# Kernel tuning notes

Hardware: AMD Instinct MI355X
Metric: run time of the kernel (lower is better)

## Reference

```python
"""Hybrid streaming-encoder residual block (1 layer).

Parallel token mixers on one RMS-normalised input, merged by per-channel sigmoid gates:
  A: chunked gMLP spatial gating. u * (W_s v + b) over blocks of 128 positions, with a
     chunk-causal (64-frame chunk) lower-block-triangular W_s per channel group.
  B: Griffin recurrent branch. Width-4 causal depthwise conv, then RG-LRU, times a GELU gate.
Then a dense SwiGLU channel mixer and a Gemma-3n style gated per-layer input embedding.
Every sub-layer uses sandwich RMSNorm.

Inputs:  x (BATCH, SEQ, D_MODEL), p (DEPTH, BATCH, SEQ, 256), per-layer weights stacked on DEPTH.
Output:  (BATCH, SEQ, D_MODEL)
"""
import jax, jax.numpy as jnp
from jax import lax

D_MODEL = 1024
BATCH = 8
SEQ = 8192
DEPTH = 1

CHUNK = 64
GMLP_BLOCK = 128
GMLP_WIDTH = D_MODEL
GMLP_GROUPS = 8
GMLP_GROUP_DIM = GMLP_WIDTH // GMLP_GROUPS
LRU_WIDTH = D_MODEL
LRU_HEADS = 16
LRU_HEAD_DIM = LRU_WIDTH // LRU_HEADS
CONV_WIDTH = 4
LRU_C = 8.0
D_FF = ((-(-8 * D_MODEL // 3) + 255) // 256) * 256
PLE_DIM = 256
EPS = 1e-6
SPLITS = (GMLP_WIDTH, 2 * GMLP_WIDTH, 2 * GMLP_WIDTH + LRU_WIDTH,
          2 * GMLP_WIDTH + 2 * LRU_WIDTH, 2 * GMLP_WIDTH + 2 * LRU_WIDTH + D_MODEL)
IN_COLS = 2 * GMLP_WIDTH + 2 * LRU_WIDTH + 2 * D_MODEL


def rms_norm(x, g):
    xf = x.astype(jnp.float32)
    y = xf * lax.rsqrt(jnp.mean(xf * xf, axis=-1, keepdims=True) + EPS)
    return (y * g.astype(jnp.float32)).astype(x.dtype)


def layer_norm(x, g, b):
    xf = x.astype(jnp.float32)
    mu = jnp.mean(xf, axis=-1, keepdims=True)
    var = jnp.mean(jnp.square(xf - mu), axis=-1, keepdims=True)
    y = (xf - mu) * lax.rsqrt(var + EPS)
    return (y * g.astype(jnp.float32) + b.astype(jnp.float32)).astype(x.dtype)


def gmlp_spatial_gate(u, v, ln_g, ln_b, w_s, b_s):
    bsz, seq, _ = v.shape
    n_blk = seq // GMLP_BLOCK
    v = layer_norm(v, ln_g, ln_b)
    vb = v.reshape(bsz, n_blk, GMLP_BLOCK, GMLP_GROUPS, GMLP_GROUP_DIM)
    chunk_id = jnp.arange(GMLP_BLOCK) // CHUNK
    mask = chunk_id[None, :] <= chunk_id[:, None]
    w = jnp.where(mask[None], w_s, jnp.zeros_like(w_s))
    mixed = jnp.einsum('gij,bnjgc->bnigc', w, vb) + b_s.T[None, None, :, :, None]
    return u * mixed.reshape(bsz, seq, GMLP_WIDTH)


def causal_depthwise_conv(x, w, b):
    c = x.shape[-1]
    y = lax.conv_general_dilated(
        x, w[:, None, :].astype(x.dtype), window_strides=(1,),
        padding=[(CONV_WIDTH - 1, 0)],
        dimension_numbers=('NWC', 'WIO', 'NWC'), feature_group_count=c)
    return y + b


def block_diag_linear(x, w, b):
    bsz, seq, _ = x.shape
    xh = x.reshape(bsz, seq, LRU_HEADS, LRU_HEAD_DIM)
    y = jnp.einsum('bshi,hij->bshj', xh, w).reshape(bsz, seq, LRU_WIDTH)
    return y + b


def rg_lru(x, w_r, b_r, w_i, b_i, lam):
    r = jax.nn.sigmoid(block_diag_linear(x, w_r, b_r).astype(jnp.float32))
    i = jax.nn.sigmoid(block_diag_linear(x, w_i, b_i).astype(jnp.float32))
    log_a = -LRU_C * r * jax.nn.softplus(-lam.astype(jnp.float32))
    a = jnp.exp(log_a)
    gated_x = jnp.sqrt(-jnp.expm1(2.0 * log_a)) * (i * x.astype(jnp.float32))

    def combine(left, right):
        a1, h1 = left
        a2, h2 = right
        return a1 * a2, a2 * h1 + h2

    _, h = lax.associative_scan(combine, (a, gated_x), axis=1)
    return h.astype(x.dtype)


def setup_inputs(seed: int = 0) -> dict:
    key = jax.random.key(seed)
    ks = iter(jax.random.split(key, 40))

    def nrm(shape, fan_in):
        return jax.random.normal(next(ks), shape, jnp.float32) * (fan_in ** -0.5)

    def gain(shape):
        return 1.0 + 0.05 * jax.random.normal(next(ks), shape, jnp.float32)

    def bias(shape, scale=0.02):
        return scale * jax.random.normal(next(ks), shape, jnp.float32)

    L = DEPTH
    x = jax.random.normal(next(ks), (BATCH, SEQ, D_MODEL), jnp.float32)
    p = jax.random.normal(next(ks), (L, BATCH, SEQ, PLE_DIM), jnp.float32)
    a0 = jax.random.uniform(next(ks), (L, LRU_WIDTH), jnp.float32, minval=0.9, maxval=0.999)
    s = a0 ** (1.0 / LRU_C)
    lru_lambda = jnp.log(s) - jnp.log1p(-s)
    return {
        "x": x,
        "p": p,
        "norm_mix_pre": gain((L, D_MODEL)),
        "norm_mix_post": gain((L, D_MODEL)),
        "w_in": nrm((L, D_MODEL, IN_COLS), D_MODEL),
        "gmlp_ln_g": gain((L, GMLP_WIDTH)),
        "gmlp_ln_b": bias((L, GMLP_WIDTH)),
        "gmlp_w_s": nrm((L, GMLP_GROUPS, GMLP_BLOCK, GMLP_BLOCK), GMLP_BLOCK),
        "gmlp_b_s": 1.0 + 0.1 * jax.random.normal(next(ks), (L, GMLP_GROUPS, GMLP_BLOCK), jnp.float32),
        "conv_w": nrm((L, CONV_WIDTH, LRU_WIDTH), CONV_WIDTH),
        "conv_b": bias((L, LRU_WIDTH)),
        "lru_w_r": nrm((L, LRU_HEADS, LRU_HEAD_DIM, LRU_HEAD_DIM), LRU_HEAD_DIM),
        "lru_b_r": bias((L, LRU_WIDTH)),
        "lru_w_i": nrm((L, LRU_HEADS, LRU_HEAD_DIM, LRU_HEAD_DIM), LRU_HEAD_DIM),
        "lru_b_i": bias((L, LRU_WIDTH)),
        "lru_lambda": lru_lambda,
        "w_branch_a": nrm((L, GMLP_WIDTH, D_MODEL), GMLP_WIDTH),
        "w_branch_b": nrm((L, LRU_WIDTH, D_MODEL), LRU_WIDTH),
        "w_out": nrm((L, D_MODEL, D_MODEL), D_MODEL),
        "norm_ffn_pre": gain((L, D_MODEL)),
        "norm_ffn_post": gain((L, D_MODEL)),
        "ffn_w_gate": nrm((L, D_MODEL, D_FF), D_MODEL),
        "ffn_w_up": nrm((L, D_MODEL, D_FF), D_MODEL),
        "ffn_w_down": nrm((L, D_FF, D_MODEL), D_FF),
        "norm_ple_pre": gain((L, D_MODEL)),
        "norm_ple_post": gain((L, D_MODEL)),
        "ple_w_in": nrm((L, PLE_DIM, D_MODEL), PLE_DIM),
        "ple_w_gate": nrm((L, D_MODEL, D_MODEL), D_MODEL),
    }


def reference(x, p, norm_mix_pre, norm_mix_post, w_in, gmlp_ln_g, gmlp_ln_b, gmlp_w_s,
              gmlp_b_s, conv_w, conv_b, lru_w_r, lru_b_r, lru_w_i, lru_b_i, lru_lambda,
              w_branch_a, w_branch_b, w_out, norm_ffn_pre, norm_ffn_post, ffn_w_gate,
              ffn_w_up, ffn_w_down, norm_ple_pre, norm_ple_post, ple_w_in, ple_w_gate):
    for l in range(DEPTH):
        h = rms_norm(x, norm_mix_pre[l])
        z = h @ w_in[l]
        u, v, xr, yr, ga, gb = jnp.split(z, SPLITS, axis=-1)
        a_out = gmlp_spatial_gate(jax.nn.gelu(u), jax.nn.gelu(v), gmlp_ln_g[l], gmlp_ln_b[l],
                                  gmlp_w_s[l], gmlp_b_s[l])
        xr = causal_depthwise_conv(xr, conv_w[l], conv_b[l])
        b_out = rg_lru(xr, lru_w_r[l], lru_b_r[l], lru_w_i[l], lru_b_i[l], lru_lambda[l]) * jax.nn.gelu(yr)
        merged = jax.nn.sigmoid(ga) * (a_out @ w_branch_a[l]) + jax.nn.sigmoid(gb) * (b_out @ w_branch_b[l])
        x = x + rms_norm(merged @ w_out[l], norm_mix_post[l])
        h = rms_norm(x, norm_ffn_pre[l])
        f = (jax.nn.silu(h @ ffn_w_gate[l]) * (h @ ffn_w_up[l])) @ ffn_w_down[l]
        x = x + rms_norm(f, norm_ffn_post[l])
        gate = jax.nn.sigmoid(rms_norm(x, norm_ple_pre[l]) @ ple_w_gate[l])
        e = p[l] @ ple_w_in[l]
        x = x + rms_norm(gate * e, norm_ple_post[l])
    return x
```

## Files before the change

### kernel.hip

```cpp
#include <hip/hip_runtime.h>
#include <hip/hip_cooperative_groups.h>
#include <cstdio>
#include <cstdint>
namespace cg = cooperative_groups;
#ifndef REP_MASK
#define REP_MASK 0
#endif
#ifndef MK_ONE
#define MK_ONE 1
#endif
namespace pg8 {
#define PG8_LAS __attribute__((address_space(3)))
typedef unsigned short bf16_t;
typedef short bf16x8 __attribute__((ext_vector_type(8)));
typedef float f32x4 __attribute__((ext_vector_type(4)));
typedef unsigned u32x4 __attribute__((ext_vector_type(4)));
constexpr int BM = 256, BK = 64, HALF = 128, HTB = HALF * BK * 2  , STAGE_BYTES = 8 * HTB, NXCD = 8, WGM = 8;

__host__ __device__ __forceinline__ int lds_byte(int r, int c) { const int st = (r >> 4) * 2 + (c >> 5), rr = r & 15, cc = c & 31, ob = rr * 64 + cc * 2; return st * 1024 + (ob ^ (((ob >> 9) & 1) << 5)); }
__host__ __device__ __forceinline__ void stage_rc(int b, int& R, int& C) { const int st = b / 1024, sb = b % 1024, swz = sb ^ (((sb >> 9) & 1) << 5); R = (st >> 1) * 16 + swz / 64; C = (st & 1) * 32 + (swz % 64) / 2; }
__host__ __device__ __forceinline__ int perm32(int rho) { const int n = rho >> 4, i = rho & 15; return 8 * (i >> 2) + 4 * n + (i & 3); }

struct Unit { int pm, pn; };
struct Gemm { const bf16_t* A; const bf16_t* Bt; int M, N, K, lda; };
// ... 71 lines not shown
        for (int t = 0; t < nt; t += 2) {
            const bool last = (t == nt - 2);
            const char* a1 = cA + (size_t)(t + 1) * kstep;
            const char* a2 = last ? nA : cA + (size_t)(t + 2) * kstep; const char* b2 = last ? nB : cB + (size_t)(t + 2) * kstep;
            const char* a3 = a2 + kstep; const char* b3 = b2 + kstep;
            if (last && has_next) S.a_ready(nxt);
            if constexpr (SP2) {
            PG8_LDB(B0, 0, 0); PG8_LDB(B1, 0, 1); PG8_SCHED; PG8_LDA(At, 0, 0); PG8_STAGE(PG8_SA(1, 1), a1 + hstepA, voffA);
            PG8_WAIT_V(8); PG8_WAIT_L(0); PG8_BAR; PG8_MMA(0, 0, At, B0); PG8_MMA(0, 1, At, B1); PG8_BAR; PG8_SCHED;
            PG8_LDA(At, 0, 1); PG8_STAGE(PG8_SB(0, 0), b2, voffB); PG8_STAGE(PG8_SB(0, 1), b2 + hstepB, voffB); PG8_STAGE(PG8_SA(0, 0), a2, voffA);
            PG8_WAIT_V(8); PG8_WAIT_L(0); PG8_BAR; PG8_MMA(1, 0, At, B0); PG8_MMA(1, 1, At, B1); PG8_BAR; PG8_SCHED;
            PG8_LDB(B0, 1, 0); PG8_LDB(B1, 1, 1); PG8_SCHED; PG8_LDA(At, 1, 0); PG8_STAGE(PG8_SA(0, 1), a2 + hstepA, voffA);
            PG8_WAIT_V(8); PG8_WAIT_L(0); PG8_BAR; PG8_MMA(0, 0, At, B0); PG8_MMA(0, 1, At, B1); PG8_BAR; PG8_SCHED;
            PG8_LDA(At, 1, 1); PG8_STAGE(PG8_SB(1, 0), b3, voffB); PG8_STAGE(PG8_SB(1, 1), b3 + hstepB, voffB); PG8_STAGE(PG8_SA(1, 0), a3, voffA);
            PG8_WAIT_V(8); PG8_WAIT_L(0); PG8_BAR; PG8_MMA(1, 0, At, B0); PG8_MMA(1, 1, At, B1); PG8_BAR; PG8_SCHED;
            } else {
            PG8_LDB(B0, 0, 0); PG8_SCHED; PG8_LDA(At, 0, 0); PG8_STAGE(PG8_SA(1, 1), a1 + hstepA, voffA);
            PG8_WAIT_L(8); PG8_BAR; PG8_WAIT_L(0); PG8_MMA(0, 0, At, B0); PG8_BAR; PG8_SCHED;
            PG8_LDB(B1, 0, 1); PG8_STAGE(PG8_SB(0, 0), b2, voffB);
            PG8_BAR; PG8_WAIT_L(0); PG8_MMA(0, 1, At, B1); PG8_BAR;
            PG8_LDA(At, 0, 1); PG8_STAGE(PG8_SA(0, 0), a2, voffA);
            PG8_BAR; PG8_WAIT_L(0); PG8_MMA(1, 0, At, B0); PG8_BAR; PG8_SCHED;
            PG8_STAGE(PG8_SB(0, 1), b2 + hstepB, voffB);
            PG8_WAIT_V(6); PG8_BAR; PG8_MMA(1, 1, At, B1); PG8_BAR;
            PG8_LDB(B0, 1, 0); PG8_SCHED; PG8_LDA(At, 1, 0); PG8_STAGE(PG8_SA(0, 1), a2 + hstepA, voffA);
            PG8_WAIT_L(8); PG8_BAR; PG8_WAIT_L(0); PG8_MMA(0, 0, At, B0); PG8_BAR; PG8_SCHED;
            PG8_LDB(B1, 1, 1); PG8_STAGE(PG8_SB(1, 0), b3, voffB);
            PG8_BAR; PG8_WAIT_L(0); PG8_MMA(0, 1, At, B1); PG8_BAR;
            PG8_LDA(At, 1, 1); PG8_STAGE(PG8_SA(1, 0), a3, voffA);
            PG8_BAR; PG8_WAIT_L(0); PG8_MMA(1, 0, At, B0); PG8_BAR; PG8_SCHED;
            PG8_STAGE(PG8_SB(1, 1), b3 + hstepB, voffB);
            PG8_WAIT_V(6); PG8_BAR; PG8_MMA(1, 1, At, B1); PG8_BAR;
            }
        }
        if constexpr (ALIGN_EPI) { if (wr == 0) PG8_BAR; }
        if constexpr (!Epi::AFTER_DRAIN) { E(acc, cur, wr, wc, fr, fq); S.done(cur); }
        if (!has_next) break;
#pragma unroll
        for (int a = 0; a < 2; ++a)
#pragma unroll
            for (int b = 0; b < 2; ++b)
#pragma unroll
                for (int m = 0; m < 4; ++m)
#pragma unroll
                    for (int n = 0; n < 2; ++n) acc[a][b][m][n] = (f32x4){0.f, 0.f, 0.f, 0.f};
        cur = nxt; cA = nA; cB = nB; ++ui;
        if constexpr (ALIGN_EPI) { if (wr == 1) PG8_BAR; }
    }
    PG8_WAIT_V(0);
    if constexpr (!ALIGN_EPI) { if (wr == 0) PG8_BAR; }
    PG8_BAR;
    if constexpr (Epi::AFTER_DRAIN) { E.fused(acc, cur, wr, wc, fr, fq, lds, wid, lane); S.done(cur); }
#undef PG8_SA
#undef PG8_SB
#undef PG8_STAGE
#undef PG8_LDA
#undef PG8_LDB
#undef PG8_MMA
#undef PG8_WAIT_V
#undef PG8_WAIT_L
#undef PG8_BAR
#undef PG8_SCHED
}
}
using pg8::bf16_t; using pg8::bf16x8; using pg8::f32x4; using pg8::u32x4; using pg8::Unit; using pg8::cvt_pk_bf16;
#define LAS __attribute__((address_space(3)))
typedef unsigned u32x2 __attribute__((ext_vector_type(2)));

constexpr int DM = 1024, BATCH = 8, SEQ = 8192, M = BATCH * SEQ, NIN = 6144, DFF = 2816, NGU = 2 * DFF, PLE = 256, ZLD = 1024;
constexpr size_t ZSEC = (size_t)M * 1024;
constexpr float EPS = 1e-6f;
constexpr size_t MiB = 1u << 20;
constexpr size_t WS_WIN = 1 * MiB, WS_WA = 13 * MiB, WS_WB = 15 * MiB, WS_WO = 17 * MiB, WS_WPG = 19 * MiB, WS_WGU = 21 * MiB, WS_WDN = 32 * MiB, WS_WPIN = 38 * MiB;
constexpr size_t WS_WSB = 38 * MiB + 512 * 1024, WS_BIASP = 38 * MiB + 768 * 1024, WS_LRT = 39 * MiB;
constexpr size_t WS_PB = 40 * MiB, WS_H = 72 * MiB, WS_Z = 200 * MiB, WS_ACT = 200 * MiB, WS_F = 552 * MiB, WS_GE = 680 * MiB, WS_END = 968 * MiB;
constexpr int NWAVES = 8, NTHR = 512, LDS_BYTES = 147456;

__device__ __forceinline__ float bf_lo(unsigned w) { return __builtin_bit_cast(float, w << 16); }
__device__ __forceinline__ float bf_hi(unsigned w) { return __builtin_bit_cast(float, w & 0xffff0000u); }
__device__ __forceinline__ float bf1(unsigned short h) { return __builtin_bit_cast(float, ((unsigned)h) << 16); }
__device__ __forceinline__ unsigned short f2bf(float f) { unsigned u = __builtin_bit_cast(unsigned, f); return (unsigned short)((u + 0x7fffu + ((u >> 16) & 1u)) >> 16); }
__device__ __forceinline__ float fsigmoid(float x) { return __builtin_amdgcn_rcpf(1.0f + __builtin_amdgcn_exp2f(-1.4426950408889634f * x)); }
__device__ __forceinline__ float fgelu(float x) { const float u = x * (0.7978845608028654f + 0.035677408136300125f * x * x); return x * __builtin_amdgcn_rcpf(1.0f + __builtin_amdgcn_exp2f(-2.8853900817779268f * u)); }
__device__ __forceinline__ float wave_sum(float v) {
#pragma unroll
    for (int o = 1; o < 64; o <<= 1) v += __shfl_xor(v, o);
    return v;
}

#define EPI_LOOP_BEGIN \
    const int row0 = u.pm * 256 + wr * 64 + fr, col0 = u.pn * 256 + wc * 32 + 8 * fq; \
    _Pragma("unroll") for (int ai = 0; ai < 2; ++ai) _Pragma("unroll") for (int m = 0; m < 4; ++m) { const size_t row = (size_t)(row0 + ai * 128 + m * 16); \
    _Pragma("unroll") for (int bj = 0; bj < 2; ++bj) { const int col = col0 + bj * 128; f32x4 v0 = acc[ai][bj][m][0], v1 = acc[ai][bj][m][1];
#define EPI_LOOP_END } }
__device__ __forceinline__ u32x4 pack8(f32x4 v0, f32x4 v1) { u32x4 w; w.x = cvt_pk_bf16(v0[0], v0[1]); w.y = cvt_pk_bf16(v0[2], v0[3]); w.z = cvt_pk_bf16(v1[0], v1[1]); w.w = cvt_pk_bf16(v1[2], v1[3]); return w; }

struct EpiZ {
    static constexpr bool PERM = true, AFTER_DRAIN = false; bf16_t* Z;
    __device__ __forceinline__ void operator()(const f32x4 (&acc)[2][2][4][2], const Unit& u, int wr, int wc, int fr, int fq) const {
        const int sec = u.pn >> 2; const int mode = (sec == 2) ? 0 : (sec >= 4 ? 2 : 1); bf16_t* Zs = Z + (size_t)sec * ZSEC;
        EPI_LOOP_BEGIN
            if (mode == 1) {
#pragma unroll
                for (int e = 0; e < 4; ++e) { v0[e] = fgelu(v0[e]); v1[e] = fgelu(v1[e]); }
            } else if (mode == 2) {
#pragma unroll
                for (int e = 0; e < 4; ++e) { v0[e] = fsigmoid(v0[e]); v1[e] = fsigmoid(v1[e]); }
            }
            *(u32x4*)(Zs + row * ZLD + (col & 1023)) = pack8(v0, v1);
        EPI_LOOP_END
    }
};
struct EpiPlain {
    static constexpr bool PERM = true, AFTER_DRAIN = false; bf16_t* O; int ldc;
    __device__ __forceinline__ void operator()(const f32x4 (&acc)[2][2][4][2], const Unit& u, int wr, int wc, int fr, int fq) const {
        EPI_LOOP_BEGIN
            *(u32x4*)(O + row * ldc + col) = pack8(v0, v1);
        EPI_LOOP_END
    }
};
__device__ __forceinline__ void mul8(f32x4& v0, f32x4& v1, const u32x4 w) { v0[0] *= bf_lo(w.x); v0[1] *= bf_hi(w.x); v0[2] *= bf_lo(w.y); v0[3] *= bf_hi(w.y); v1[0] *= bf_lo(w.z); v1[1] *= bf_hi(w.z); v1[2] *= bf_lo(w.w); v1[3] *= bf_hi(w.w); }
__device__ __forceinline__ void add8(f32x4& v0, f32x4& v1, const u32x4 w) { v0[0] += bf_lo(w.x); v0[1] += bf_hi(w.x); v0[2] += bf_lo(w.y); v0[3] += bf_hi(w.y); v1[0] += bf_lo(w.z); v1[1] += bf_hi(w.z); v1[2] += bf_lo(w.w); v1[3] += bf_hi(w.w); }
template <bool ADD> struct EpiGate {
    static constexpr bool PERM = true, AFTER_DRAIN = false; bf16_t* O; const bf16_t* G; int ld;
    __device__ __forceinline__ void operator()(const f32x4 (&acc)[2][2][4][2], const Unit& u, int wr, int wc, int fr, int fq) const {
        const int row0 = u.pm * 256 + wr * 64 + fr, col0 = u.pn * 256 + wc * 32 + 8 * fq;
#pragma unroll
        for (int ai = 0; ai < 2; ++ai) {
            u32x4 gw[4][2], ow[4][2];
#pragma unroll
            for (int m = 0; m < 4; ++m)
#pragma unroll
                for (int bj = 0; bj < 2; ++bj) { const size_t off = (size_t)(row0 + ai * 128 + m * 16) * ld + col0 + bj * 128; gw[m][bj] = *(const u32x4*)(G + off); if (ADD) ow[m][bj] = *(const u32x4*)(O + off); }
#pragma unroll
            for (int m = 0; m < 4; ++m)
#pragma unroll
                for (int bj = 0; bj < 2; ++bj) { const size_t off = (size_t)(row0 + ai * 128 + m * 16) * ld + col0 + bj * 128; f32x4 v0 = acc[ai][bj][m][0], v1 = acc[ai][bj][m][1];
                    mul8(v0, v1, gw[m][bj]); if (ADD) add8(v0, v1, ow[m][bj]);
                    *(u32x4*)(O + off) = pack8(v0, v1); }
        }
    }
};
struct EpiSwiglu {
    static constexpr bool PERM = true, AFTER_DRAIN = false; bf16_t* O;
    __device__ __forceinline__ void operator()(const f32x4 (&acc)[2][2][4][2], const Unit& u, int wr, int wc, int fr, int fq) const {
        EPI_LOOP_BEGIN
            const int hid = u.pn * 128 + bj * 64 + wc * 16 + 4 * fq; (void)col;
            f32x4 o;
#pragma unroll
            for (int e = 0; e < 4; ++e) o[e] = v0[e] * fsigmoid(v0[e]) * v1[e];
            u32x2 w; w.x = cvt_pk_bf16(o[0], o[1]); w.y = cvt_pk_bf16(o[2], o[3]);
            *(u32x2*)(O + row * DFF + hid) = w;
        EPI_LOOP_END
    }
};
struct EpiSigMul {
    static constexpr bool PERM = true, AFTER_DRAIN = false; bf16_t* O;
    __device__ __forceinline__ void operator()(const f32x4 (&acc)[2][2][4][2], const Unit& u, int wr, int wc, int fr, int fq) const {
        const int row0 = u.pm * 256 + wr * 64 + fr, col0 = u.pn * 256 + wc * 32 + 8 * fq;
#pragma unroll
        for (int ai = 0; ai < 2; ++ai) {
            u32x4 ow[4][2];
#pragma unroll
            for (int m = 0; m < 4; ++m)
#pragma unroll
                for (int bj = 0; bj < 2; ++bj) ow[m][bj] = *(const u32x4*)(O + (size_t)(row0 + ai * 128 + m * 16) * DM + col0 + bj * 128);
#pragma unroll
            for (int m = 0; m < 4; ++m)
#pragma unroll
                for (int bj = 0; bj < 2; ++bj) { f32x4 v0 = acc[ai][bj][m][0], v1 = acc[ai][bj][m][1];
#pragma unroll
                    for (int e = 0; e < 4; ++e) { v0[e] = fsigmoid(v0[e]); v1[e] = fsigmoid(v1[e]); }
                    mul8(v0, v1, ow[m][bj]);
                    *(u32x4*)(O + (size_t)(row0 + ai * 128 + m * 16) * DM + col0 + bj * 128) = pack8(v0, v1); }
        }
    }
};

struct PanelOrder {
    int nN, pm;
    __device__ void init(int N, int pm_) { nN = N / 256; pm = pm_; }
    __device__ bool next(int i, Unit& u) const { if (i >= nN) return false; u.pm = pm; u.pn = i; return true; }
    __device__ __forceinline__ void a_ready(const Unit&) const {}
    __device__ __forceinline__ void done(const Unit&) const {}
};
template <int MODE> __device__ __forceinline__ void transpose_item(const float* W, int K, int N, bf16_t* WT, LAS float* scr, int item, int lane) {
    const int nblk = N / 32, kb = item / nblk, nb = item % nblk, k0 = 64 * kb, n0 = 32 * nb;
    float tv[32];
#pragma unroll
    for (int i = 0; i < 32; ++i) tv[i] = W[(size_t)(k0 + 2 * i + (lane >> 5)) * N + n0 + (lane & 31)];
#pragma unroll
// ... 196 lines not shown
    constexpr int NT = SEQ / 128;
    LAS bf16_t* wl = (LAS bf16_t*)lds;
    LAS bf16_t* xrl = (LAS bf16_t*)(lds + 36864);
    LAS float* cwl = (LAS float*)(lds + 74592);
    LAS float* alb = (LAS float*)(lds + 75616);
    LAS float* gil = (LAS float*)(lds + 112480);
    LAS float* sA = (LAS float*)(lds + 130912);
    LAS float* sH = sA + 256;
    LAS float* cry = sH + 256;
#pragma unroll
    for (int it = 0; it < 4; ++it) { const int q = tid + 512 * it, row = q >> 3, c8 = q & 7, gate = row >> 7, k = (row >> 5) & 3, j = row & 31;
        *(LAS u32x4*)(wl + row * 72 + c8 * 8) = *(const u32x4*)(LRT + ((size_t)((gate * 16 + hd) * 4 + k) * 64 + jo + j) * 64 + c8 * 8); }
    if (tid < 128) cwl[tid] = conv_w[(tid >> 5) * DM + ch0 + jo + (tid & 31)];
    else if (tid < 192) { const int wq = (tid - 128) >> 5, ch = ch0 + jo + (tid & 31); cwl[128 + (tid - 128)] = BIASP[wq * DM + ch]; cwl[192 + (tid - 128)] = wq ? conv_b[ch] : BIASP[2 * DM + ch]; }
    if (tid < 64) cry[tid] = 0.f;
    const int sid = tid & 255, sc = sid & 31, seg = sid >> 5;
    const bf16_t* xbase = Z + ((size_t)b * SEQ + (sid >> 3)) * ZLD + 2 * ZSEC + ch0 + (sid & 7) * 8;
    const bf16_t* xhalo = Z + ((size_t)b * SEQ + (sid < 24 ? (sid >> 3) : 0)) * ZLD + 2 * ZSEC + ch0 + (sid & 7) * 8 - (ptrdiff_t)3 * ZLD;
    const bf16_t* gbase = Z + ((size_t)b * SEQ + 16 * seg) * ZLD + 3 * ZSEC + ch0 + jo + sc;
    bf16_t* obase = BO + ((size_t)b * SEQ + 16 * seg) * DM + ch0 + jo + sc;
    u32x4 rq[4], hq; unsigned gy[16];
#define MB_LOAD_RAW(tile) do { const bf16_t* xp_ = xbase + (size_t)(tile) * 128 * ZLD; _Pragma("unroll") for (int it = 0; it < 4; ++it) rq[it] = *(const u32x4*)(xp_ + (size_t)(32 * it) * ZLD); \
        hq = *(const u32x4*)(xhalo + (size_t)((tile) > 0 ? (tile) : 1) * 128 * ZLD); } while (0)
#define MB_STORE_RAW(buf) do { LAS bf16_t* xd_ = xrl + (buf) * 9432; _Pragma("unroll") for (int it = 0; it < 4; ++it) *(LAS u32x4*)(xd_ + (3 + (sid >> 3) + 32 * it) * 72 + (sid & 7) * 8) = rq[it]; \
        if (sid < 24) *(LAS u32x4*)(xd_ + (sid >> 3) * 72 + (sid & 7) * 8) = hq; } while (0)
#define MB_LOAD_GY(tile) do { _Pragma("unroll") for (int s_ = 0; s_ < 16; ++s_) gy[s_] = (unsigned)gbase[((size_t)(tile) * 128 + s_) * ZLD]; } while (0)
    const int t_ = 32 * wave + l31;
#define MB_MFMA(GATE, buf, a0_, a1_) do { const LAS bf16_t* xs_ = xrl + (buf) * 9432; _Pragma("unroll") for (int e_ = 0; e_ < 16; ++e_) { a0_[e_] = 0.f; a1_[e_] = 0.f; } \
        _Pragma("unroll") for (int ks = 0; ks < 16; ks += 2) { \
            const bf16x8 w0_ = *(const LAS bf16x8*)(wl + (((GATE) * 4 + (ks >> 2)) * 32 + l31) * 72 + 16 * (ks & 3) + 8 * hh), x0_ = *(const LAS bf16x8*)(xs_ + (t_ + (ks >> 2)) * 72 + 16 * (ks & 3) + 8 * hh); \
            const bf16x8 w1_ = *(const LAS bf16x8*)(wl + (((GATE) * 4 + ((ks + 1) >> 2)) * 32 + l31) * 72 + 16 * ((ks + 1) & 3) + 8 * hh), x1_ = *(const LAS bf16x8*)(xs_ + (t_ + ((ks + 1) >> 2)) * 72 + 16 * ((ks + 1) & 3) + 8 * hh); \
            a0_ = __builtin_amdgcn_mfma_f32_32x32x16_bf16(w0_, x0_, a0_, 0, 0, 0); a1_ = __builtin_amdgcn_mfma_f32_32x32x16_bf16(w1_, x1_, a1_, 0, 0, 0); \
            if ((ks & 2) != 0) __builtin_amdgcn_sched_barrier(0); } \
        } while (0)
#define MB_EW_R(accA, accB, dst) do { const LAS float* bsl_ = cwl + 128; const LAS float* c2l_ = cwl + 192; \
        _Pragma("unroll") for (int i = 0; i < 4; ++i) { f32x4 o_; const f32x4 bs_ = *(const LAS f32x4*)(bsl_ + 8 * i + 4 * hh), c2_ = *(const LAS f32x4*)(c2l_ + 8 * i + 4 * hh); \
            _Pragma("unroll") for (int j = 0; j < 4; ++j) o_[j] = __builtin_amdgcn_exp2f(-c2_[j] * fsigmoid(((accA)[4 * i + j] + (accB)[4 * i + j]) + bs_[j])); \
            *(LAS f32x4*)((dst) + t_ * 36 + 8 * i + 4 * hh) = o_; } } while (0)
#define MB_EW_I(accA, accB, buf, dst) do { const LAS bf16_t* xs_ = xrl + (buf) * 9432; const LAS float* bsl_ = cwl + 160; const LAS float* c2l_ = cwl + 224; \
        _Pragma("unroll") for (int i = 0; i < 4; ++i) { f32x4 xc_ = *(const LAS f32x4*)(c2l_ + 8 * i + 4 * hh); const f32x4 bs_ = *(const LAS f32x4*)(bsl_ + 8 * i + 4 * hh); \
            _Pragma("unroll") for (int k = 0; k < 4; ++k) { const u32x2 w_ = *(const LAS u32x2*)(xs_ + (t_ + k) * 72 + jo + 8 * i + 4 * hh); const f32x4 cw_ = *(const LAS f32x4*)(cwl + k * 32 + 8 * i + 4 * hh); \
                xc_[0] += cw_[0] * bf_lo(w_.x); xc_[1] += cw_[1] * bf_hi(w_.x); xc_[2] += cw_[2] * bf_lo(w_.y); xc_[3] += cw_[3] * bf_hi(w_.y); } \
            f32x4 o_; \
            _Pragma("unroll") for (int j = 0; j < 4; ++j) o_[j] = fsigmoid(((accA)[4 * i + j] + (accB)[4 * i + j]) + bs_[j]) * xc_[j]; \
            *(LAS f32x4*)((dst) + t_ * 36 + 8 * i + 4 * hh) = o_; } } while (0)
    if (!is_c) { MB_LOAD_RAW(0); hq = (u32x4){0u, 0u, 0u, 0u}; MB_STORE_RAW(0); MB_LOAD_RAW(1); MB_STORE_RAW(1); MB_LOAD_RAW(2); MB_LOAD_GY(0); }
    LDS_BARRIER();
    f32x16 accR0, accR1, accI0, accI1;
    if (is_c) { MB_MFMA(0, 0, accR0, accR1); MB_MFMA(1, 0, accI0, accI1); MB_EW_R(accR0, accR1, alb); MB_EW_I(accI0, accI1, 0, gil); MB_MFMA(0, 1, accR0, accR1); }
    LDS_BARRIER();
    float a16[16], g16[16];
    for (int tile = 0; tile < NT; ++tile) {
        if (is_c) { MB_MFMA(1, (tile + 1) & 1, accI0, accI1); MB_EW_R(accR0, accR1, alb + ((tile + 1) & 1) * 4608); }
        else {
            const LAS float* al = alb + (tile & 1) * 4608; float A = 1.f, Hh = 0.f;
#pragma unroll
            for (int s = 0; s < 16; ++s) { const float av = al[(16 * seg + s) * 36 + sc]; a16[s] = av; g16[s] = __builtin_amdgcn_sqrtf(fmaxf(1.0f - av * av, 0.f)) * gil[(16 * seg + s) * 36 + sc]; A *= av; Hh = av * Hh + g16[s]; }
            sA[seg * 32 + sc] = A; sH[seg * 32 + sc] = Hh;
            MB_STORE_RAW(tile & 1);
            MB_LOAD_RAW(tile + 3 < NT ? tile + 3 : NT - 1);
        }
        LDS_BARRIER();
        if (is_c) { MB_MFMA(0, tile & 1, accR0, accR1); MB_EW_I(accI0, accI1, (tile + 1) & 1, gil); }
        else {
            float h = cry[(tile & 1) * 32 + sc];
#pragma unroll
            for (int s = 0; s < 7; ++s) { const float As = sA[s * 32 + sc], Hs = sH[s * 32 + sc]; h = (s < seg) ? As * h + Hs : h; }
            bf16_t* op = obase + (size_t)tile * 128 * DM;
#pragma unroll
            for (int s = 0; s < 16; ++s) { h = a16[s] * h + g16[s]; op[(size_t)s * DM] = f2bf(h * __builtin_bit_cast(float, gy[s] << 16)); }
            if (seg == 7) cry[((tile + 1) & 1) * 32 + sc] = h;
            MB_LOAD_GY(tile + 1 < NT ? tile + 1 : NT - 1);
        }
        LDS_BARRIER();
    }
#undef MB_LOAD_RAW
#undef MB_STORE_RAW
#undef MB_LOAD_GY
#undef MB_MFMA
#undef MB_EW_R
#undef MB_EW_I
}

__device__ __forceinline__ void grid_barrier(unsigned* bar) {
    asm volatile("s_waitcnt vmcnt(0)" ::: "memory");
    __syncthreads();
    if (threadIdx.x == 0) {
        __builtin_amdgcn_fence(__ATOMIC_RELEASE, "agent");
        const unsigned G = gridDim.x;
        const unsigned old = __hip_atomic_fetch_add(bar, 1u, __ATOMIC_RELAXED, __HIP_MEMORY_SCOPE_AGENT);
        const unsigned target = (old / G + 1u) * G;
        while (__hip_atomic_load(bar, __ATOMIC_RELAXED, __HIP_MEMORY_SCOPE_AGENT) < target) __builtin_amdgcn_s_sleep(2);
        __builtin_amdgcn_fence(__ATOMIC_ACQUIRE, "agent");
        asm volatile("s_waitcnt vmcnt(0)" ::: "memory");
    }
    __syncthreads();
}
typedef const __attribute__((address_space(4))) Args* KArgs;
__device__ __forceinline__ KArgs kargs() {
#if defined(__HIP_DEVICE_COMPILE__)
    auto p0 = __builtin_amdgcn_kernarg_segment_ptr(); KArgs p = (KArgs)p0; asm volatile("" : "+s"(p)); return p;
#else
    return nullptr;
#endif
}
constexpr int NPHASE = 12;
__global__ void __launch_bounds__(NTHR, 2) fwd_kernel(Args args) {
    extern __shared__ __attribute__((aligned(16))) unsigned char lds_raw[];
    LAS unsigned char* lds = (LAS unsigned char*)lds_raw;
    const int lo = args.ph_lo, hi = args.ph_hi;
#define IN(k) (lo <= (k) && (k) < hi)
#define SEAM(k) do { if (IN(k) && IN((k) + 1)) { if ((k) == 0) cg::this_grid().sync(); else grid_barrier((unsigned*)kargs()->ws); } } while (0)
#define PH KArgs ka = kargs(); unsigned char* ws = ka->ws; bf16_t* Z = (bf16_t*)(ws + WS_Z); bf16_t* H = (bf16_t*)(ws + WS_H); const int G = gridDim.x, bx = blockIdx.x; (void)Z; (void)H; (void)G; (void)bx;
#define WV const int lane = threadIdx.x & 63, wave = __builtin_amdgcn_readfirstlane(threadIdx.x >> 6);
    typedef pg8::StaticOrder SO;
    typedef PanelOrder PO;
    if (IN(0)) { PH WV prologue(ka, lds, bx * NWAVES + wave, G * NWAVES, wave, lane); __syncthreads(); }
    SEAM(0);
    if (IN(1)) { PH pg8::Gemm g{H, (const bf16_t*)(ws + WS_WIN), M, NIN, DM, DM}; SO S; S.init(M, NIN, G, bx); EpiZ E{Z};
        pg8::gemm_phase<EpiZ, SO, true, true>(lds, g, S, E); }
    SEAM(1);
    if (IN(2)) { PH mixerB_unit(lds, ((((bx >> 4) << 3) | (bx & 7)) << 1) | ((bx >> 3) & 1), Z, (bf16_t*)ka->out + (size_t)M * DM, (const bf16_t*)(ws + WS_LRT), (const float*)(ws + WS_BIASP), ka->in[9], ka->in[10]); }
    if (IN(3)) { PH for (int u = bx; u < M / 128; u += G) mixerA_unit(lds, u, Z, (bf16_t*)ka->out, (const bf16_t*)(ws + WS_WSB), ka->in[5], ka->in[6], ka->in[8]); }
    SEAM(3);
    if (IN(4)) { PH
        { SO S; S.init(M, DM, G, bx); pg8::Gemm g{(const bf16_t*)ka->out, (const bf16_t*)(ws + WS_WA), M, DM, DM, DM}; EpiGate<false> E{Z + ZSEC, Z + 4 * ZSEC, ZLD}; pg8::gemm_phase<EpiGate<false>, SO, true, true>(lds, g, S, E); }
        __syncthreads();
        { SO S; S.init(M, DM, G, bx); pg8::Gemm g{(const bf16_t*)ka->out + (size_t)M * DM, (const bf16_t*)(ws + WS_WB), M, DM, DM, DM}; EpiGate<true> E{Z + ZSEC, Z + 5 * ZSEC, ZLD}; pg8::gemm_phase<EpiGate<true>, SO, true, true>(lds, g, S, E); }
        __syncthreads();
    }
    SEAM(4);
    if (IN(5)) { PH PO S; S.init(DM, bx); pg8::Gemm g{Z + ZSEC, (const bf16_t*)(ws + WS_WO), M, DM, DM, ZLD}; EpiPlain E{Z + 2 * ZSEC, ZLD}; pg8::gemm_phase<EpiPlain, PO, true, true>(lds, g, S, E); __syncthreads(); }
    if (IN(6)) { PH WV norm_pass<false, true>((const unsigned char*)(ka->in[0] + (size_t)bx * 256 * DM), (size_t)DM * 4, Z + 2 * ZSEC + (size_t)bx * 256 * ZLD, ZLD, ka->in[3], (unsigned char*)ka->out + ((size_t)bx << 20), (size_t)DM * 2, ka->in[19], H + (size_t)bx * 256 * DM, wave, lane); }
    SEAM(6);
    if (IN(7)) { PH pg8::Gemm g{H, (const bf16_t*)(ws + WS_WGU), M, NGU, DM, DM}; SO S; S.init(M, NGU, G, bx); EpiSwiglu E{(bf16_t*)(ws + WS_ACT)};
        pg8::gemm_phase<EpiSwiglu, SO, true, true>(lds, g, S, E); }
    SEAM(7);
    if (IN(8)) { PH pg8::Gemm g{(const bf16_t*)(ws + WS_ACT), (const bf16_t*)(ws + WS_WDN), M, DM, DFF, DFF}; SO S; S.init(M, DM, G, bx); EpiPlain E{(bf16_t*)(ws + WS_F), DM};
        pg8::gemm_phase<EpiPlain, SO, true, true>(lds, g, S, E); }
    SEAM(8);
    if (IN(9)) { PH WV bf16_t* F = (bf16_t*)(ws + WS_F) + (size_t)bx * 256 * DM; norm_pass<true, true>((const unsigned char*)ka->out + ((size_t)bx << 20), (size_t)DM * 2, F, DM, ka->in[20], (unsigned char*)F, (size_t)DM * 2, ka->in[24], H + (size_t)bx * 256 * DM, wave, lane); __syncthreads(); }
    if (IN(10)) { PH
        { PO S; S.init(DM, bx); pg8::Gemm g{(const bf16_t*)(ws + WS_PB), (const bf16_t*)(ws + WS_WPIN), M, DM, PLE, PLE}; EpiPlain E{(bf16_t*)(ws + WS_GE), DM}; pg8::gemm_phase<EpiPlain, PO, true, true>(lds, g, S, E); }
        __syncthreads();
        { PO S; S.init(DM, bx); pg8::Gemm g{H, (const bf16_t*)(ws + WS_WPG), M, DM, DM, DM}; EpiSigMul E{(bf16_t*)(ws + WS_GE)}; pg8::gemm_phase<EpiSigMul, PO, true, true>(lds, g, S, E); }
        __syncthreads();
    }
    if (IN(11)) { PH WV norm_pass<true, false>((const unsigned char*)(ws + WS_F) + (size_t)bx * 256 * DM * 2, (size_t)DM * 2, (const bf16_t*)(ws + WS_GE) + (size_t)bx * 256 * DM, DM, ka->in[25], (unsigned char*)(ka->out + (size_t)bx * 256 * DM), (size_t)DM * 4, nullptr, nullptr, wave, lane); }
#undef PH
#undef WV
#undef IN
#undef SEAM
}

extern "C" void kernel_launch(void* const* d_in, const int* in_sizes, int n_in, void* d_out, int out_size, void* d_ws, size_t ws_size, hipStream_t stream) {
    static int grid = 0;
    if (grid == 0) {
        if (n_in != 28 || in_sizes[0] != M * DM || out_size != M * DM || ws_size < WS_END) { fprintf(stderr, "kernel_launch: unexpected shapes (n_in %d, in0 %d, out %d, ws %zu)\n", n_in, n_in > 0 ? in_sizes[0] : -1, out_size, ws_size); grid = -1; return; }
        int dev = 0, cus = 0, per_cu = 0;
        if (hipGetDevice(&dev) != hipSuccess || hipDeviceGetAttribute(&cus, hipDeviceAttributeMultiprocessorCount, dev) != hipSuccess) { grid = -1; return; }
        if (hipFuncSetAttribute((const void*)fwd_kernel, hipFuncAttributeMaxDynamicSharedMemorySize, LDS_BYTES) != hipSuccess) { fprintf(stderr, "kernel_launch: hipFuncSetAttribute failed\n"); grid = -1; return; }
        if (hipOccupancyMaxActiveBlocksPerMultiprocessor(&per_cu, (const void*)fwd_kernel, NTHR, LDS_BYTES) != hipSuccess || per_cu < 1) { fprintf(stderr, "kernel_launch: occupancy query says %d\n", per_cu); per_cu = 1; }
        (void)hipGetLastError();
        grid = cus * 1;
        if (grid != M / 256) { fprintf(stderr, "kernel_launch: built for a 256-CU device (one workgroup per 256-row panel); got %d CUs\n", cus); grid = -1; return; }
    }
    if (grid < 0) return;
    if (hipMemsetAsync(d_ws, 0, 256, stream) != hipSuccess) { fprintf(stderr, "kernel_launch: memset failed\n"); return; }
    Args a{};
    for (int i = 0; i < 28; ++i) a.in[i] = (const float*)d_in[i];
    a.out = (float*)d_out; a.ws = (unsigned char*)d_ws;
#if MK_ONE
    a.ph_lo = 0; a.ph_hi = NPHASE;
    void* kargs[] = {&a};
    hipError_t e = hipLaunchCooperativeKernel((const void*)fwd_kernel, dim3(grid), dim3(NTHR), kargs, LDS_BYTES, stream);
    if (e != hipSuccess) fprintf(stderr, "kernel_launch: cooperative launch failed: %s (grid %d)\n", hipGetErrorString(e), grid);
#else
    for (int k = 0; k < NPHASE; ++k) for (int rep = 0; rep < 1 + ((REP_MASK >> k) & 1); ++rep) { a.ph_lo = k; a.ph_hi = k + 1; hipLaunchKernelGGL(fwd_kernel, dim3(grid), dim3(NTHR), LDS_BYTES, stream, a); }
#endif
}
```

Baseline: 3.162 ms.

## Replace flat grid barrier with hierarchical per-XCD barrier; vectorise epilogue activations

Replaces the single-counter grid barrier with a two-level barrier. Workgroups first gather per XCD, and one leader per XCD then joins a top-level counter, which is meant to cut contention on one atomic across all 256 workgroups and cross-die traffic. The barrier adds spin timeouts and a setup phase that counts workgroups per XCD, and it needs a larger zeroed workspace region. The in-projection epilogue GELU and sigmoid are also rewritten as 4-wide vector helpers. The barrier adds complexity, and if XCD counts are wrong it risks deadlock or a silent timeout break.

```diff
diff --git a/kernel.hip b/kernel.hip
--- a/kernel.hip
+++ b/kernel.hip
@@ -177,6 +177,12 @@
 __device__ __forceinline__ unsigned short f2bf(float f) { unsigned u = __builtin_bit_cast(unsigned, f); return (unsigned short)((u + 0x7fffu + ((u >> 16) & 1u)) >> 16); }
 __device__ __forceinline__ float fsigmoid(float x) { return __builtin_amdgcn_rcpf(1.0f + __builtin_amdgcn_exp2f(-1.4426950408889634f * x)); }
 __device__ __forceinline__ float fgelu(float x) { const float u = x * (0.7978845608028654f + 0.035677408136300125f * x * x); return x * __builtin_amdgcn_rcpf(1.0f + __builtin_amdgcn_exp2f(-2.8853900817779268f * u)); }
+__device__ __forceinline__ f32x4 fgelu4(f32x4 x) { const f32x4 t = x * (x * x * 0.035677408136300125f + 0.7978845608028654f) * (-2.8853900817779268f);
+    f32x4 e; e[0] = __builtin_amdgcn_exp2f(t[0]); e[1] = __builtin_amdgcn_exp2f(t[1]); e[2] = __builtin_amdgcn_exp2f(t[2]); e[3] = __builtin_amdgcn_exp2f(t[3]);
+    const f32x4 d = e + 1.0f; f32x4 r; r[0] = __builtin_amdgcn_rcpf(d[0]); r[1] = __builtin_amdgcn_rcpf(d[1]); r[2] = __builtin_amdgcn_rcpf(d[2]); r[3] = __builtin_amdgcn_rcpf(d[3]); return x * r; }
+__device__ __forceinline__ f32x4 fsigmoid4(f32x4 x) { const f32x4 t = x * (-1.4426950408889634f);
+    f32x4 e; e[0] = __builtin_amdgcn_exp2f(t[0]); e[1] = __builtin_amdgcn_exp2f(t[1]); e[2] = __builtin_amdgcn_exp2f(t[2]); e[3] = __builtin_amdgcn_exp2f(t[3]);
+    const f32x4 d = e + 1.0f; f32x4 r; r[0] = __builtin_amdgcn_rcpf(d[0]); r[1] = __builtin_amdgcn_rcpf(d[1]); r[2] = __builtin_amdgcn_rcpf(d[2]); r[3] = __builtin_amdgcn_rcpf(d[3]); return r; }
 __device__ __forceinline__ float wave_sum(float v) {
 #pragma unroll
     for (int o = 1; o < 64; o <<= 1) v += __shfl_xor(v, o);
@@ -195,13 +201,8 @@
     __device__ __forceinline__ void operator()(const f32x4 (&acc)[2][2][4][2], const Unit& u, int wr, int wc, int fr, int fq) const {
         const int sec = u.pn >> 2; const int mode = (sec == 2) ? 0 : (sec >= 4 ? 2 : 1); bf16_t* Zs = Z + (size_t)sec * ZSEC;
         EPI_LOOP_BEGIN
-            if (mode == 1) {
-#pragma unroll
-                for (int e = 0; e < 4; ++e) { v0[e] = fgelu(v0[e]); v1[e] = fgelu(v1[e]); }
-            } else if (mode == 2) {
-#pragma unroll
-                for (int e = 0; e < 4; ++e) { v0[e] = fsigmoid(v0[e]); v1[e] = fsigmoid(v1[e]); }
-            }
+            if (mode == 1) { v0 = fgelu4(v0); v1 = fgelu4(v1); }
+            else if (mode == 2) { v0 = fsigmoid4(v0); v1 = fsigmoid4(v1); }
             *(u32x4*)(Zs + row * ZLD + (col & 1023)) = pack8(v0, v1);
         EPI_LOOP_END
     }
@@ -564,17 +565,71 @@
 #undef MB_EW_I
 }
 
-__device__ __forceinline__ void grid_barrier(unsigned* bar) {
+typedef __attribute__((address_space(1))) unsigned gu32;
+#define XB_TMO      128
+#define XB_XCNT(j)  (256  + 64 * (j))
+#define XB_XSUB(j)  (1280 + 64 * (j))
+#define XB_XGEN(j)  (2304 + 64 * (j))
+#define XB_TOP      3328
+#define XB_TOPGEN   3392
+#define XCD_BAR_WORDS 3456
+#define XB_SPIN_CAP (1u << 18)
+
+__device__ __forceinline__ unsigned xb_ld(unsigned* p)              { return __hip_atomic_load(p, __ATOMIC_RELAXED, __HIP_MEMORY_SCOPE_AGENT); }
+__device__ __forceinline__ unsigned xb_add(unsigned* p, unsigned v) { return __hip_atomic_fetch_add(p, v, __ATOMIC_RELAXED, __HIP_MEMORY_SCOPE_AGENT); }
+__device__ __forceinline__ unsigned xb_xcc_id() { return (unsigned)__builtin_amdgcn_s_getreg((3 << 11) | 20) & 0xFu; }
+#define XB_SPIN(cond, bar) do { unsigned _sp = 0; while (cond) { __builtin_amdgcn_s_sleep(1); \
+    if ((++_sp & 255u) == 0u) { if (xb_ld(&(bar)[XB_TMO])) break; if (_sp > XB_SPIN_CAP) { atomicAdd(&(bar)[XB_TMO], 1u); break; } } } } while (0)
+
+struct XcdBarrier {
+    unsigned* bar; unsigned x;
+    volatile LAS unsigned* st;
+};
+
+__device__ __forceinline__ XcdBarrier xcd_barrier_post(unsigned* bar, volatile LAS unsigned* st) {
+    XcdBarrier b; b.bar = bar; b.x = xb_xcc_id(); b.st = st;
+    if (threadIdx.x == 0) (void)xb_add(&bar[XB_XCNT(b.x)], 1u);
+    return b;
+}
+__device__ __forceinline__ void xcd_barrier_complete(unsigned* bar, unsigned x, unsigned& nloc, unsigned& nx) {
+    const unsigned G = gridDim.x * gridDim.y * gridDim.z;
+    unsigned sum, cnt, mine, sp = 0u;
+    for (;;) {
+        sum = 0u; cnt = 0u; mine = 0u;
+#pragma unroll
+        for (unsigned j = 0; j < 16; ++j) { const unsigned c = xb_ld(&bar[XB_XCNT(j)]); sum += c; cnt += (c > 0u) ? 1u : 0u; mine = (j == x) ? c : mine; }
+        if (sum == G) break;
+        __builtin_amdgcn_s_sleep(1);
+        if ((++sp & 255u) == 0u) { if (xb_ld(&bar[XB_TMO])) break; if (sp > XB_SPIN_CAP) { atomicAdd(&bar[XB_TMO], 1u); break; } }
+    }
+    nloc = mine > 0u ? mine : 1u; nx = cnt > 0u ? cnt : 1u;
+}
+
+__device__ __forceinline__ void xcd_barrier(const XcdBarrier& b) {
     asm volatile("s_waitcnt vmcnt(0)" ::: "memory");
     __syncthreads();
     if (threadIdx.x == 0) {
-        __builtin_amdgcn_fence(__ATOMIC_RELEASE, "agent");
-        const unsigned G = gridDim.x;
-        const unsigned old = __hip_atomic_fetch_add(bar, 1u, __ATOMIC_RELAXED, __HIP_MEMORY_SCOPE_AGENT);
-        const unsigned target = (old / G + 1u) * G;
-        while (__hip_atomic_load(bar, __ATOMIC_RELAXED, __HIP_MEMORY_SCOPE_AGENT) < target) __builtin_amdgcn_s_sleep(2);
-        __builtin_amdgcn_fence(__ATOMIC_ACQUIRE, "agent");
-        asm volatile("s_waitcnt vmcnt(0)" ::: "memory");
+        unsigned* bar = b.bar;
+        __builtin_amdgcn_s_waitcnt(0);
+        unsigned nloc = b.st[0], nx = b.st[1];
+        if (nloc == 0u) { xcd_barrier_complete(bar, b.x, nloc, nx); b.st[0] = nloc; b.st[1] = nx; }
+        const unsigned old = xb_add(&bar[XB_XSUB(b.x)], 1u);
+        const unsigned gen = old / nloc;
+        if (old + 1u == (gen + 1u) * nloc) {
+            __builtin_amdgcn_fence(__ATOMIC_RELEASE, "agent");
+            asm volatile("s_waitcnt vmcnt(0)" ::: "memory");
+            const unsigned og = xb_add(&bar[XB_TOP], 1u);
+            const unsigned tg = og / nx;
+            if (og + 1u == (tg + 1u) * nx) xb_add(&bar[XB_TOPGEN], 1u);
+            else XB_SPIN(xb_ld(&bar[XB_TOPGEN]) == tg, bar);
+            __builtin_amdgcn_fence(__ATOMIC_ACQUIRE, "agent");
+            xb_add(&bar[XB_XGEN(b.x)], 1u);
+            asm volatile("s_waitcnt vmcnt(0)" ::: "memory");
+        } else {
+            XB_SPIN(xb_ld(&bar[XB_XGEN(b.x)]) == gen, bar);
+            __builtin_amdgcn_fence(__ATOMIC_ACQUIRE, "agent");
+            asm volatile("s_waitcnt vmcnt(0)" ::: "memory");
+        }
     }
     __syncthreads();
 }
@@ -591,8 +646,13 @@
     extern __shared__ __attribute__((aligned(16))) unsigned char lds_raw[];
     LAS unsigned char* lds = (LAS unsigned char*)lds_raw;
     const int lo = args.ph_lo, hi = args.ph_hi;
+    volatile LAS unsigned* bst = (volatile LAS unsigned*)(lds + LDS_BYTES - 64);
+    if (threadIdx.x == 0) { bst[0] = 0u; bst[1] = 0u; }
+    __syncthreads();
+    XcdBarrier xbar; xbar.bar = (unsigned*)args.ws; xbar.x = 0; xbar.st = bst;
+    if (hi - lo > 1) xbar = xcd_barrier_post((unsigned*)args.ws, bst);
 #define IN(k) (lo <= (k) && (k) < hi)
-#define SEAM(k) do { if (IN(k) && IN((k) + 1)) { if ((k) == 0) cg::this_grid().sync(); else grid_barrier((unsigned*)kargs()->ws); } } while (0)
+#define SEAM(k) do { if (IN(k) && IN((k) + 1)) { if ((k) == 0) cg::this_grid().sync(); else xcd_barrier(xbar); } } while (0)
 #define PH KArgs ka = kargs(); unsigned char* ws = ka->ws; bf16_t* Z = (bf16_t*)(ws + WS_Z); bf16_t* H = (bf16_t*)(ws + WS_H); const int G = gridDim.x, bx = blockIdx.x; (void)Z; (void)H; (void)G; (void)bx;
 #define WV const int lane = threadIdx.x & 63, wave = __builtin_amdgcn_readfirstlane(threadIdx.x >> 6);
     typedef pg8::StaticOrder SO;
@@ -648,7 +708,7 @@
         if (grid != M / 256) { fprintf(stderr, "kernel_launch: built for a 256-CU device (one workgroup per 256-row panel); got %d CUs\n", cus); grid = -1; return; }
     }
     if (grid < 0) return;
-    if (hipMemsetAsync(d_ws, 0, 256, stream) != hipSuccess) { fprintf(stderr, "kernel_launch: memset failed\n"); return; }
+    if (hipMemsetAsync(d_ws, 0, 16384, stream) != hipSuccess) { fprintf(stderr, "kernel_launch: memset failed\n"); return; }
     Args a{};
     for (int i = 0; i < 28; ++i) a.in[i] = (const float*)d_in[i];
     a.out = (float*)d_out; a.ws = (unsigned char*)d_ws;
```

After: 3.116 ms. Within noise of the previous version (-1.5%).
